# Kernel optimization log

Hardware: AMD Instinct MI355X
Metric: run time of the kernel (lower is better)

## Reference

```python
"""Hybrid bidirectional encoder trunk: DEPTH pre-norm residual layers over a 2-D token grid.

Even layers: one combined input projection whose columns feed two parallel head groups,
  A = grouped-query attention (per-head RMS-normalised q/k, 2-D axial rotary positions), and
  B = multi-head latent attention (low-rank q and kv latents, decoupled shared rotary key with
      the same 2-D axial rotary scheme). Their head outputs are concatenated and pass through
  one output projection.
Odd layers: C = 2-D neighbourhood attention (clamped min(8,ROWS) x 16 window, keys/values
  gathered per query, learned per-head 2-D relative position bias).
Every layer is followed by a squared-ReLU MLP. Final RMSNorm.

Inputs: x (BATCH, SEQ, D_MODEL) float32 plus per-layer parameter stacks.
Output: (BATCH, SEQ, D_MODEL).
"""
import jax, jax.numpy as jnp
from jax import lax

D_MODEL = 1024
BATCH = 4
SEQ = 8192
DEPTH = 2

GRID_W = 64
HEAD_DIM = 64
Q_BLOCK = 128
ROPE_THETA = 10000.0
EPS = 1e-6
A_HEADS = 8
A_KV_HEADS = 2
B_HEADS = 8
B_Q_RANK = 384
B_KV_RANK = 256
B_NOPE = 64
B_ROPE = 32
B_V = 64
C_HEADS = 16
C_WIN_ROWS = 8
C_WIN_COLS = 16
D_FF = 4 * D_MODEL

A_Q = A_HEADS * HEAD_DIM
A_KV = A_KV_HEADS * HEAD_DIM
EVEN_SPLITS = (A_Q, A_Q + A_KV, A_Q + 2 * A_KV, A_Q + 2 * A_KV + B_Q_RANK,
               A_Q + 2 * A_KV + B_Q_RANK + B_KV_RANK)
EVEN_IN = A_Q + 2 * A_KV + B_Q_RANK + B_KV_RANK + B_ROPE
MIX_WIDTH = A_HEADS * HEAD_DIM + B_HEADS * B_V
C_WIDTH = C_HEADS * HEAD_DIM
N_EVEN = (DEPTH + 1) // 2
N_ODD = DEPTH // 2


def rmsnorm(x, g):
    xf = x.astype(jnp.float32)
    y = xf * lax.rsqrt(jnp.mean(xf * xf, axis=-1, keepdims=True) + EPS)
    return (y * g.astype(jnp.float32)).astype(x.dtype)


def rope_1d(x, pos):
    d = x.shape[-1]
    inv = ROPE_THETA ** (-jnp.arange(0, d, 2, dtype=jnp.float32) / d)
    ang = pos[:, None] * inv[None, :]
    cos = jnp.cos(ang)[:, None, :].astype(x.dtype)
    sin = jnp.sin(ang)[:, None, :].astype(x.dtype)
    x1, x2 = jnp.split(x, 2, axis=-1)
    return jnp.concatenate([x1 * cos - x2 * sin, x2 * cos + x1 * sin], axis=-1)


def axial_rope(x, row, col):
    xr, xc = jnp.split(x, 2, axis=-1)
    return jnp.concatenate([rope_1d(xr, row), rope_1d(xc, col)], axis=-1)


def block_attention(q, k, v, scale):
    """Bidirectional softmax attention swept over 128-query blocks.
    q: (B,S,Hq,D) k: (B,S,Hkv,D) v: (B,S,Hkv,Dv) -> (B,S,Hq,Dv)."""
    b, s, hq, d = q.shape
    hkv = k.shape[2]
    g = hq // hkv
    nblk = s // Q_BLOCK
    qb = q.reshape(b, nblk, Q_BLOCK, hkv, g, d).transpose(1, 0, 3, 4, 2, 5)
    kt = k.transpose(0, 2, 1, 3)
    vt = v.transpose(0, 2, 1, 3)

    def one(qblk):
        sc = jnp.einsum('bkgqd,bksd->bkgqs', qblk, kt).astype(jnp.float32) * scale
        p = jax.nn.softmax(sc, axis=-1).astype(vt.dtype)
        return jnp.einsum('bkgqs,bksd->bkgqd', p, vt)

    o = lax.map(one, qb)
    return o.transpose(1, 0, 4, 2, 3, 5).reshape(b, s, hq, -1)


def hybrid_attention(h, w_in, a_q_norm, a_k_norm, b_q_norm, b_w_uq, b_kv_norm, b_w_ukv,
                     w_out, row, col):
    b, s, _ = h.shape
    z = h @ w_in
    qa, ka, va, cq, ckv, kr = jnp.split(z, EVEN_SPLITS, axis=-1)
    qa = axial_rope(rmsnorm(qa.reshape(b, s, A_HEADS, HEAD_DIM), a_q_norm), row, col)
    ka = axial_rope(rmsnorm(ka.reshape(b, s, A_KV_HEADS, HEAD_DIM), a_k_norm), row, col)
    va = va.reshape(b, s, A_KV_HEADS, HEAD_DIM)
    oa = block_attention(qa, ka, va, HEAD_DIM ** -0.5)
    qb = (rmsnorm(cq, b_q_norm) @ b_w_uq).reshape(b, s, B_HEADS, B_NOPE + B_ROPE)
    q_nope, q_rope = jnp.split(qb, (B_NOPE,), axis=-1)
    q_rope = axial_rope(q_rope, row, col)
    kvb = (rmsnorm(ckv, b_kv_norm) @ b_w_ukv).reshape(b, s, B_HEADS, B_NOPE + B_V)
    k_nope, vb = jnp.split(kvb, (B_NOPE,), axis=-1)
    k_rope = axial_rope(kr[:, :, None, :], row, col)
    q_full = jnp.concatenate([q_nope, q_rope], axis=-1)
    k_full = jnp.concatenate([k_nope, jnp.broadcast_to(k_rope, (b, s, B_HEADS, B_ROPE))], axis=-1)
    ob = block_attention(q_full, k_full, vb, (B_NOPE + B_ROPE) ** -0.5)
    mixed = jnp.concatenate([oa.reshape(b, s, -1), ob.reshape(b, s, -1)], axis=-1)
    return mixed @ w_out


def neighbourhood_attention(h, w_qkv, rpb, w_out):
    b, s, _ = h.shape
    rows = s // GRID_W
    wr = min(C_WIN_ROWS, rows)
    wc = C_WIN_COLS
    nblk = s // Q_BLOCK
    q, k, v = jnp.split(h @ w_qkv, 3, axis=-1)
    q = q.reshape(b, s, C_HEADS, HEAD_DIM).transpose(0, 2, 1, 3)
    k = k.reshape(b, s, C_HEADS, HEAD_DIM).transpose(0, 2, 1, 3)
    v = v.reshape(b, s, C_HEADS, HEAD_DIM).transpose(0, 2, 1, 3)
    t = jnp.arange(s, dtype=jnp.int32)
    qr, qc = t // GRID_W, t % GRID_W
    rs = jnp.clip(qr - wr // 2, 0, rows - wr)
    cs = jnp.clip(qc - wc // 2, 0, GRID_W - wc)
    kr = rs[:, None, None] + jnp.arange(wr, dtype=jnp.int32)[None, :, None]
    kc = cs[:, None, None] + jnp.arange(wc, dtype=jnp.int32)[None, None, :]
    idx = (kr * GRID_W + kc).reshape(s, wr * wc)
    ridx = jnp.broadcast_to(kr - qr[:, None, None] + (C_WIN_ROWS - 1), (s, wr, wc)).reshape(s, -1)
    cidx = jnp.broadcast_to(kc - qc[:, None, None] + (C_WIN_COLS - 1), (s, wr, wc)).reshape(s, -1)
    qbk = q.reshape(b, C_HEADS, nblk, Q_BLOCK, HEAD_DIM).transpose(2, 0, 1, 3, 4)
    blk = lambda a: a.reshape(nblk, Q_BLOCK, -1)
    scale = HEAD_DIM ** -0.5

    def one(args):
        qblk, iblk, rblk, cblk = args
        kg = jnp.take(k, iblk, axis=2)
        vg = jnp.take(v, iblk, axis=2)
        bias = rpb[:, rblk, cblk].astype(jnp.float32)
        sc = jnp.einsum('bhqd,bhqkd->bhqk', qblk, kg).astype(jnp.float32) * scale + bias[None]
        p = jax.nn.softmax(sc, axis=-1).astype(vg.dtype)
        return jnp.einsum('bhqk,bhqkd->bhqd', p, vg)

    o = lax.map(one, (qbk, blk(idx), blk(ridx), blk(cidx)))
    o = o.transpose(1, 0, 3, 2, 4).reshape(b, s, C_WIDTH)
    return o @ w_out


def sq_relu_mlp(h, w_up, w_down):
    u = jax.nn.relu(h @ w_up)
    return (u * u) @ w_down


def setup_inputs(seed: int = 0) -> dict:
    key = jax.random.key(seed)
    ks = jax.random.split(key, 20)

    def w(k, shape, fan_in):
        return jax.random.normal(k, shape, jnp.float32) * (fan_in ** -0.5)

    def gain(k, shape):
        return 1.0 + 0.05 * jax.random.normal(k, shape, jnp.float32)

    return {
        "x": jax.random.normal(ks[0], (BATCH, SEQ, D_MODEL), jnp.float32),
        "norm_mix": gain(ks[1], (DEPTH, D_MODEL)),
        "ev_w_in": w(ks[2], (N_EVEN, D_MODEL, EVEN_IN), D_MODEL),
        "ev_a_q_norm": gain(ks[3], (N_EVEN, HEAD_DIM)),
        "ev_a_k_norm": gain(ks[4], (N_EVEN, HEAD_DIM)),
        "ev_b_q_norm": gain(ks[5], (N_EVEN, B_Q_RANK)),
        "ev_b_w_uq": w(ks[6], (N_EVEN, B_Q_RANK, B_HEADS * (B_NOPE + B_ROPE)), B_Q_RANK),
        "ev_b_kv_norm": gain(ks[7], (N_EVEN, B_KV_RANK)),
        "ev_b_w_ukv": w(ks[8], (N_EVEN, B_KV_RANK, B_HEADS * (B_NOPE + B_V)), B_KV_RANK),
        "ev_w_out": w(ks[9], (N_EVEN, MIX_WIDTH, D_MODEL), MIX_WIDTH),
        "od_w_qkv": w(ks[10], (N_ODD, D_MODEL, 3 * C_WIDTH), D_MODEL),
        "od_rpb": 0.1 * jax.random.normal(ks[11], (N_ODD, C_HEADS, 2 * C_WIN_ROWS - 1, 2 * C_WIN_COLS - 1), jnp.float32),
        "od_w_out": w(ks[12], (N_ODD, C_WIDTH, D_MODEL), C_WIDTH),
        "norm_ffn": gain(ks[13], (DEPTH, D_MODEL)),
        "ffn_w_up": w(ks[14], (DEPTH, D_MODEL, D_FF), D_MODEL),
        "ffn_w_down": w(ks[15], (DEPTH, D_FF, D_MODEL), D_FF),
        "final_norm": gain(ks[16], (D_MODEL,)),
    }


def reference(x, norm_mix, ev_w_in, ev_a_q_norm, ev_a_k_norm, ev_b_q_norm, ev_b_w_uq,
              ev_b_kv_norm, ev_b_w_ukv, ev_w_out, od_w_qkv, od_rpb, od_w_out,
              norm_ffn, ffn_w_up, ffn_w_down, final_norm):
    s = x.shape[1]
    t = jnp.arange(s, dtype=jnp.int32)
    row = (t // GRID_W).astype(jnp.float32)
    col = (t % GRID_W).astype(jnp.float32)
    h = x
    for layer in range(DEPTH):
        i = layer // 2
        hn = rmsnorm(h, norm_mix[layer])
        if layer % 2 == 0:
            h = h + hybrid_attention(hn, ev_w_in[i], ev_a_q_norm[i], ev_a_k_norm[i],
                                     ev_b_q_norm[i], ev_b_w_uq[i], ev_b_kv_norm[i],
                                     ev_b_w_ukv[i], ev_w_out[i], row, col)
        else:
            h = h + neighbourhood_attention(hn, od_w_qkv[i], od_rpb[i], od_w_out[i])
        h = h + sq_relu_mlp(rmsnorm(h, norm_ffn[layer]), ffn_w_up[layer], ffn_w_down[layer])
    return rmsnorm(h, final_norm)
```

## Files before the change

kernel.hip:

```cpp
#include <hip/hip_runtime.h>
#include <hip/hip_cooperative_groups.h>
#include <hip/hip_bf16.h>
#include <cstdio>
#include <cstdint>
#include <cmath>
namespace cg = cooperative_groups;
namespace pg8 {
#define PG8_LAS __attribute__((address_space(3)))
typedef unsigned short bf16_t;
typedef short bf16x8 __attribute__((ext_vector_type(8)));
typedef float f32x4 __attribute__((ext_vector_type(4)));
typedef unsigned u32x4 __attribute__((ext_vector_type(4)));
constexpr int BM = 256, BK = 64, HALF = 128, HTB = HALF * BK * 2  , STAGE_BYTES = 8 * HTB, NXCD = 8, WGM = 8;

__host__ __device__ __forceinline__ int lds_byte(int r, int c) { const int st = (r >> 4) * 2 + (c >> 5), rr = r & 15, cc = c & 31, ob = rr * 64 + cc * 2; return st * 1024 + (ob ^ (((ob >> 9) & 1) << 5)); }
__host__ __device__ __forceinline__ void stage_rc(int b, int& R, int& C) { const int st = b / 1024, sb = b % 1024, swz = sb ^ (((sb >> 9) & 1) << 5); R = (st >> 1) * 16 + swz / 64; C = (st & 1) * 32 + (swz % 64) / 2; }
__host__ __device__ __forceinline__ int perm32(int rho) { const int n = rho >> 4, i = rho & 15; return 8 * (i >> 2) + 4 * n + (i & 3); }

struct Unit { int pm, pn; };
struct Gemm { const bf16_t* A; const bf16_t* Bt; int M, N, K; };

struct StaticOrder {
    int nM, nN, nwg, G, c, rep = 1;
    __host__ __device__ void init(int M, int N, int G_, int c_) { nM = M / BM; nN = N / BM; nwg = nM * nN; G = G_; c = c_; }
// ... 195 lines not shown
            PG8_LDB(B1, 0, 1); PG8_STAGE(PG8_SB(0, 0), b2, voffB);
            PG8_BAR; PG8_WAIT_L(0); PG8_MMA(0, 1, At, B1); PG8_BAR;
            PG8_LDA(At, 0, 1); PG8_STAGE(PG8_SA(0, 0), a2, voffA);
            PG8_BAR; PG8_WAIT_L(0); PG8_MMA(1, 0, At, B0); PG8_BAR; PG8_SCHED;
            PG8_STAGE(PG8_SB(0, 1), b2 + hstep, voffB);
            PG8_WAIT_V(6); PG8_BAR; PG8_MMA(1, 1, At, B1); PG8_BAR;
            PG8_LDB(B0, 1, 0); PG8_SCHED; PG8_LDA(At, 1, 0); PG8_STAGE(PG8_SA(0, 1), a2 + hstep, voffA);
            PG8_WAIT_L(8); PG8_BAR; PG8_WAIT_L(0); PG8_MMA(0, 0, At, B0); PG8_BAR; PG8_SCHED;
            PG8_LDB(B1, 1, 1); PG8_STAGE(PG8_SB(1, 0), b3, voffB);
            PG8_BAR; PG8_WAIT_L(0); PG8_MMA(0, 1, At, B1); PG8_BAR;
            PG8_LDA(At, 1, 1); PG8_STAGE(PG8_SA(1, 0), a3, voffA);
            PG8_BAR; PG8_WAIT_L(0); PG8_MMA(1, 0, At, B0); PG8_BAR; PG8_SCHED;
            PG8_STAGE(PG8_SB(1, 1), b3 + hstep, voffB);
            PG8_WAIT_V(6); PG8_BAR; PG8_MMA(1, 1, At, B1); PG8_BAR;
            }
        }
        if constexpr (ALIGN_EPI) { if (wr == 0) PG8_BAR; }
        if constexpr (!Epi::AFTER_DRAIN) { E(acc, cur, wr, wc, fr, fq); S.done(cur); }
        if (!has_next) break;
#pragma unroll
        for (int a = 0; a < 2; ++a)
#pragma unroll
            for (int b = 0; b < 2; ++b)
#pragma unroll
                for (int m = 0; m < 4; ++m)
#pragma unroll
                    for (int n = 0; n < 2; ++n) acc[a][b][m][n] = (f32x4){0.f, 0.f, 0.f, 0.f};
        cur = nxt; cA = nA; cB = nB; ++ui;
        if constexpr (ALIGN_EPI) { if (wr == 1) PG8_BAR; }
    }
    PG8_WAIT_V(0);
    if constexpr (!ALIGN_EPI) { if (wr == 0) PG8_BAR; }
    PG8_BAR;
    if constexpr (Epi::AFTER_DRAIN) { E.fused(acc, cur, wr, wc, fr, fq, lds, wid, lane); S.done(cur); }
#undef PG8_SA
#undef PG8_SB
#undef PG8_STAGE
#undef PG8_LDA
#undef PG8_LDB
#undef PG8_MMA
#undef PG8_WAIT_V
#undef PG8_WAIT_L
#undef PG8_BAR
#undef PG8_SCHED
}
}
namespace att {
using bf16x8 = __attribute__((ext_vector_type(8))) short;
using s16x4 = __attribute__((ext_vector_type(4))) short;
using f32x16 = __attribute__((ext_vector_type(16))) float;
using u32x4 = __attribute__((ext_vector_type(4))) unsigned;
typedef unsigned short bf16_t;
#define ALAS __attribute__((address_space(3)))
constexpr int KSLOT = 12288, VSLOT = 8192;
constexpr int NSLOT = 4;
constexpr int L_K = 0, L_V = NSLOT * KSLOT, L_WS = L_V + NSLOT * VSLOT, L_OST = L_WS + 8 * 64 * 4, L_RPB = L_OST + 8 * 4096, L_END = L_RPB + 2048;
constexpr float THR = 8.f;
constexpr float LOG2E = 1.4426950408889634f;
struct Desc { const bf16_t *Q0, *Q1, *K0, *K1, *V; bf16_t* O; int q0p, q1p, k0p, k1p, vp, op; };
struct Next { const bf16_t *K0, *K1, *V; int k0p, k1p, vp; long rowbase; int tlo, thi, dqk; };

__device__ __forceinline__ int crow(int r, int hi) { return (r & 3) + 8 * (r >> 2) + 4 * hi; }
typedef float f32x2_t __attribute__((ext_vector_type(2))); typedef __bf16 bf16x2_t __attribute__((ext_vector_type(2)));
__device__ __forceinline__ unsigned cvtpk_s(float lo, float hi) { f32x2_t v = {lo, hi}; bf16x2_t b = __builtin_convertvector(v, bf16x2_t); return __builtin_bit_cast(unsigned, b); }
__device__ __forceinline__ float bf2f(short s) { return __uint_as_float(((unsigned)(unsigned short)s) << 16); }
typedef short v4i16_t __attribute__((ext_vector_type(4)));
__device__ __forceinline__ s16x4 vtr(const ALAS unsigned char* p) { return __builtin_bit_cast(s16x4, __builtin_amdgcn_ds_read_tr16_b64_v4i16((ALAS v4i16_t*)p)); }
__device__ __forceinline__ void dma16(const void* g, ALAS unsigned char* l) { unsigned keep; const unsigned dst = (unsigned)__builtin_amdgcn_readfirstlane((int)(unsigned)(uintptr_t)l);
    asm volatile("s_mov_b32 %0, m0\n\ts_mov_b32 m0, %2\n\ts_nop 0\n\tglobal_load_lds_dwordx4 %1, off\n\ts_mov_b32 m0, %0" : "=&s"(keep) : "v"(g), "s"(dst) : "memory"); }
__device__ __forceinline__ float xhalf_max(float m) { auto rr = __builtin_amdgcn_permlane32_swap(__float_as_uint(m), __float_as_uint(m), false, false); return fmaxf(__uint_as_float(rr[0]), __uint_as_float(rr[1])); }
__device__ __forceinline__ float xhalf_sum(float m) { auto rr = __builtin_amdgcn_permlane32_swap(__float_as_uint(m), __float_as_uint(m), false, false); return __uint_as_float(rr[0]) + __uint_as_float(rr[1]); }
__device__ __forceinline__ void sincos_acc(float x, float& s, float& c) {
    const float k = rintf(x * 0.6366197723675814f);
    float r = fmaf(-k, 1.5707962513e+00f, x); r = fmaf(-k, 7.5497894159e-08f, r); r = fmaf(-k, 5.3903029534e-15f, r);
    const int q = ((int)k) & 3; const float r2 = r * r;
    const float sp = r + r * r2 * (-1.6666654611e-1f + r2 * (8.3321608736e-3f + r2 * (-1.9515295891e-4f)));
    const float cp = 1.f + r2 * (-0.5f + r2 * (4.166664568298827e-2f + r2 * (-1.388731625493765e-3f + r2 * 2.443315711809948e-5f)));
    const float s0 = (q & 1) ? cp : sp, c0 = (q & 1) ? sp : cp;
    s = (q & 2) ? -s0 : s0; c = ((q + 1) & 2) ? -c0 : c0;
}

template <int DQK, int MODE, int HALF = -1>
__device__ __forceinline__ void unit(const Desc& d, long rowbase, int q0, int tlo, int thi, const float* rpb_h, ALAS unsigned char* shm, bool pre, bool has_next, const Next& nx) {
    constexpr int ND = DQK / 16;
#define N0(r) ((HALF != 1) || (r) >= 12)
#define N1(r) ((HALF != 0) || (r) < 4)
#define NKG(kg) ((kg) == 0 ? (HALF != 1) : (kg) == 3 ? (HALF != 0) : true)
    const int tid = threadIdx.x, lane = tid & 63, r32 = lane & 31, hi = lane >> 5;
    const int wid = __builtin_amdgcn_readfirstlane(tid >> 6);
    ALAS float* wsf = (ALAS float*)(shm + L_WS) + wid * 64;
    ALAS float* rpbs = (ALAS float*)(shm + L_RPB);
    const bf16_t* ksrc0 = d.K0 + (rowbase + lane) * (long)d.k0p + wid * 8;
    const bf16_t* ksrc1 = d.K1 + (rowbase + lane) * (long)d.k1p + (wid & 3) * 8;
    const bf16_t* vsrc = d.V + (rowbase + 16 * (wid & 3) + (lane >> 2)) * (long)d.vp + (wid >> 2) * 32 + (lane & 3) * 8;
#define ATT_ISSUE_K(t, koff) do { \
        dma16(ksrc0 + (long)(t) * 64 * d.k0p, shm + L_K + (koff) + wid * 1024); \
        if (DQK == 96) { dma16(ksrc1 + (long)(t) * 64 * d.k1p, shm + L_K + (koff) + (8 + (wid & 3)) * 1024); } } while (0)
#define ATT_ISSUE_V(t, voff) dma16(vsrc + (long)(t) * 64 * d.vp, shm + L_V + (voff) + wid * 1024)
#define ATT_WAITBAR() asm volatile("s_waitcnt vmcnt(0) lgkmcnt(0)\n\ts_barrier" ::: "memory")
    if (!pre) {
    ATT_ISSUE_K(tlo, 0); ATT_ISSUE_V(tlo, 0);
    if (tlo + 1 <= thi) { ATT_ISSUE_K(tlo + 1, KSLOT); ATT_ISSUE_V(tlo + 1, VSLOT); }
    if (tlo + 2 <= thi) { ATT_ISSUE_K(tlo + 2, 2 * KSLOT); ATT_ISSUE_V(tlo + 2, 2 * VSLOT); }
    }
    const int tq = q0 + wid * 32 + r32;
    if (MODE == 1) { for (int i = tid; i < 15 * 32; i += 512) { const int dr = i >> 5, j = i & 31; rpbs[i] = (j < 31) ? rpb_h[dr * 31 + j] * LOG2E : -INFINITY; } }
    bf16x8 qr[ND];
    { const bf16_t* qp = d.Q0 + (rowbase + tq) * (long)d.q0p + hi * 8;
#pragma unroll
      for (int d0 = 0; d0 < 4; ++d0) qr[d0] = *(const bf16x8*)(qp + d0 * 16); }
    if constexpr (DQK == 96) {
        const bf16_t* qp = d.Q1 + (rowbase + tq) * (long)d.q1p + hi * 8;
#pragma unroll
        for (int dd = 0; dd < 2; ++dd) {
            const bf16x8 raw = *(const bf16x8*)(qp + dd * 16); const u32x4 w = __builtin_bit_cast(u32x4, raw); u32x4 pw;
#pragma unroll
            for (int j = 0; j < 4; ++j) pw[j] = (unsigned)__shfl_xor((int)w[j], 32);
            const bf16x8 par = __builtin_bit_cast(bf16x8, pw);
            const float pos = (dd == 0) ? (float)(tq >> 6) : (float)(tq & 63);
            float ov[8];
#pragma unroll
            for (int e = 0; e < 8; ++e) { const float inv = exp2f(-(float)e * (13.287712379549449f / 8.0f)); float s, c; sincos_acc(pos * inv, s, c);
                const float x = bf2f(raw[e]), y = bf2f(par[e]); ov[e] = hi == 0 ? x * c - y * s : x * c + y * s; }
            u32x4 o4; o4.x = cvtpk_s(ov[0], ov[1]); o4.y = cvtpk_s(ov[2], ov[3]); o4.z = cvtpk_s(ov[4], ov[5]); o4.w = cvtpk_s(ov[6], ov[7]);
            qr[4 + dd] = __builtin_bit_cast(bf16x8, o4);
        }
    }
    float mhat = 0.f, l_reg = 0.f; f32x16 o[2]; o[0] = f32x16{}; o[1] = f32x16{}; f32x16 negm = f32x16{};
    bool first = true;
    const int qrow = tq >> 6, qc = tq & 63;
    const int wrow = __builtin_amdgcn_readfirstlane(qrow);
    const int rs = min(max(wrow - 4, 0), 120);
    const int cs = min(max(qc - 8, 0), 48);
    unsigned co[32];
    if (MODE == 1) {
#pragma unroll
        for (int r = 0; r < 16; ++r) { const int kc = crow(r, hi), kc1 = kc + 32;
            co[r] = (((unsigned)(kc - cs) < 16u) ? (unsigned)(kc - qc + 15) : 31u) * 4u; co[16 + r] = (((unsigned)(kc1 - cs) < 16u) ? (unsigned)(kc1 - qc + 15) : 31u) * 4u; }
    }
    const unsigned tb_addr = (unsigned)(uintptr_t)(shm + L_RPB);
#define ATT_KRD(KOFF) do { const ALAS unsigned char* ka_ = shm + L_K + (KOFF) + hi * 1024 + r32 * 16; \
        _Pragma("unroll") for (int d0 = 0; d0 < ND; ++d0) { kf[2 * d0] = *(const ALAS bf16x8*)(ka_ + d0 * 2048); kf[2 * d0 + 1] = *(const ALAS bf16x8*)(ka_ + d0 * 2048 + 512); } } while (0)
#define ATT_QK2(P0, P1, d0) do { if ((d0) == 0) { P0 = __builtin_amdgcn_mfma_f32_32x32x16_bf16(kf[0], qr[0], negm, 0, 0, 0); P1 = __builtin_amdgcn_mfma_f32_32x32x16_bf16(kf[1], qr[0], negm, 0, 0, 0); } \
            else { P0 = __builtin_amdgcn_mfma_f32_32x32x16_bf16(kf[2 * (d0)], qr[d0], P0, 0, 0, 0); P1 = __builtin_amdgcn_mfma_f32_32x32x16_bf16(kf[2 * (d0) + 1], qr[d0], P1, 0, 0, 0); } } while (0)
#define ATT_QKM(P0, P1) do { _Pragma("unroll") for (int d0 = 0; d0 < ND; ++d0) ATT_QK2(P0, P1, d0); } while (0)
#define ATT_VRD(VOFF) do { const ALAS unsigned char* va_ = shm + L_V + (VOFF) + ((lane >> 4) & 1) * 32 + (lane & 3) * 8 + (4 * hi + ((lane & 15) >> 2)) * 64; \
        _Pragma("unroll") for (int kg = 0; kg < 4; ++kg) _Pragma("unroll") for (int dh = 0; dh < 2; ++dh) if (NKG(kg)) { \
            vf[(kg * 2 + dh) * 2] = vtr(va_ + dh * 4096 + kg * 1024); vf[(kg * 2 + dh) * 2 + 1] = vtr(va_ + dh * 4096 + kg * 1024 + 512); } } while (0)
#define ATT_VWAIT() do {} while (0)
#define ATT_VF(kg, dh) ((bf16x8){vf[((kg) * 2 + (dh)) * 2][0], vf[((kg) * 2 + (dh)) * 2][1], vf[((kg) * 2 + (dh)) * 2][2], vf[((kg) * 2 + (dh)) * 2][3], vf[((kg) * 2 + (dh)) * 2 + 1][0], vf[((kg) * 2 + (dh)) * 2 + 1][1], vf[((kg) * 2 + (dh)) * 2 + 1][2], vf[((kg) * 2 + (dh)) * 2 + 1][3]})
#define ATT_ACTIVE(t) ((MODE == 0) || ((t) >= rs && (t) <= rs + 7))
    const unsigned kaddr0 = (unsigned)(uintptr_t)(shm + L_K) + hi * 1024 + r32 * 16;
    const unsigned vaddr0 = (unsigned)(uintptr_t)(shm + L_V) + ((lane >> 4) & 1) * 32 + (lane & 3) * 8 + (4 * hi + ((lane & 15) >> 2)) * 64;
    bf16x8 kf[2 * ND]; s16x4 vf[16];
    f32x16 p0 = f32x16{}, p1 = f32x16{};
    u32x4 pw[4] = {};
#define ATT_KEEP_PV() do { asm volatile("" :: "v"(pw[0]), "v"(pw[1]), "v"(pw[2]), "v"(pw[3])); \
        asm volatile("" :: "v"(vf[0]), "v"(vf[1]), "v"(vf[2]), "v"(vf[3]), "v"(vf[4]), "v"(vf[5]), "v"(vf[6]), "v"(vf[7]), "v"(vf[8]), "v"(vf[9]), "v"(vf[10]), "v"(vf[11]), "v"(vf[12]), "v"(vf[13]), "v"(vf[14]), "v"(vf[15])); } while (0)
#define ATT_KEEP_K() do { if constexpr (ND == 4) asm volatile("" :: "v"(kf[0]), "v"(kf[1]), "v"(kf[2]), "v"(kf[3]), "v"(kf[4]), "v"(kf[5]), "v"(kf[6]), "v"(kf[7])); \
        else asm volatile("" :: "v"(kf[0]), "v"(kf[1]), "v"(kf[2]), "v"(kf[3]), "v"(kf[4]), "v"(kf[5]), "v"(kf[6]), "v"(kf[7]), "v"(kf[8 % (2 * ND)]), "v"(kf[9 % (2 * ND)]), "v"(kf[10 % (2 * ND)]), "v"(kf[11 % (2 * ND)])); } while (0)
    ATT_WAITBAR();
    for (int t = tlo; t <= thi; ++t) {
        const int buf = (t - tlo) & 3;
        if (t + 3 <= thi) { ATT_ISSUE_K(t + 3, ((buf + 3) & 3) * KSLOT); ATT_ISSUE_V(t + 3, ((buf + 3) & 3) * VSLOT); }
        const bool act = ATT_ACTIVE(t);
        if (act) { ATT_KRD(buf * KSLOT); ATT_QKM(p0, p1); if (MODE == 0) ATT_VRD(buf * VSLOT); }
        __builtin_amdgcn_sched_barrier(0);
        if (act) {
            if (MODE == 1) {
                float bb[32];
                const ALAS unsigned char* rb = shm + L_RPB + (t - wrow + 7) * 128;
#pragma unroll
                for (int e = 0; e < 16; ++e) { bb[e] = N0(e) ? *(const ALAS float*)(rb + co[e]) : 0.f; bb[16 + e] = N1(e) ? *(const ALAS float*)(rb + co[16 + e]) : 0.f; }
#pragma unroll
                for (int e = 0; e < 16; ++e) { if (N0(e)) p0[e] += bb[e]; if (N1(e)) p1[e] += bb[16 + e]; }
                ATT_VRD(buf * VSLOT);
            }
            float rm0 = -INFINITY, rm1 = -INFINITY;
#pragma unroll
            for (int r = 0; r < 16; r += 2) { if (N0(r)) rm0 = fmaxf(fmaxf(rm0, p0[r]), p0[r + 1]); if (N1(r)) rm1 = fmaxf(fmaxf(rm1, p1[r]), p1[r + 1]); }
            float rm = fmaxf(rm0, rm1);
            rm = xhalf_max(rm);
            if (first || __any(rm > THR)) {
                const float dl = first ? rm : fmaxf(rm, 0.f);
                mhat += dl;
#pragma unroll
                for (int r = 0; r < 16; ++r) { if (N0(r)) p0[r] -= dl; if (N1(r)) p1[r] -= dl; negm[r] = -mhat; }
                if (!first) { const float f = exp2f(-dl); l_reg *= f; if (hi == 0) wsf[r32] = f;
#pragma unroll
                    for (int r = 0; r < 16; ++r) { const float fr_ = wsf[crow(r, hi)]; o[0][r] *= fr_; o[1][r] *= fr_; } }
                first = false;
            }
            float sa0 = 0.f, sa1 = 0.f, sa2 = 0.f, sa3 = 0.f;
#pragma unroll
            for (int r = 0; r < 16; r += 4) { if (N0(r)) { p0[r] = __builtin_amdgcn_exp2f(p0[r]); p0[r + 1] = __builtin_amdgcn_exp2f(p0[r + 1]); p0[r + 2] = __builtin_amdgcn_exp2f(p0[r + 2]); p0[r + 3] = __builtin_amdgcn_exp2f(p0[r + 3]);
                sa0 += p0[r]; sa1 += p0[r + 1]; sa2 += p0[r + 2]; sa3 += p0[r + 3]; } else { p0[r] = 0.f; p0[r + 1] = 0.f; p0[r + 2] = 0.f; p0[r + 3] = 0.f; } }
#pragma unroll
            for (int j = 0; j < 4; ++j) { pw[0][j] = cvtpk_s(p0[2 * j], p0[2 * j + 1]); pw[1][j] = cvtpk_s(p0[8 + 2 * j], p0[8 + 2 * j + 1]); }
            ATT_VWAIT();
#pragma unroll
            for (int kg = 0; kg < 2; ++kg)
#pragma unroll
                for (int dh = 0; dh < 2; ++dh) if (NKG(kg)) o[dh] = __builtin_amdgcn_mfma_f32_32x32x16_bf16(__builtin_bit_cast(bf16x8, pw[kg]), ATT_VF(kg, dh), o[dh], 0, 0, 0);
            __builtin_amdgcn_sched_barrier(0);
#pragma unroll
            for (int r = 0; r < 16; r += 4) { if (N1(r)) { p1[r] = __builtin_amdgcn_exp2f(p1[r]); p1[r + 1] = __builtin_amdgcn_exp2f(p1[r + 1]); p1[r + 2] = __builtin_amdgcn_exp2f(p1[r + 2]); p1[r + 3] = __builtin_amdgcn_exp2f(p1[r + 3]);
                sa0 += p1[r]; sa1 += p1[r + 1]; sa2 += p1[r + 2]; sa3 += p1[r + 3]; } else { p1[r] = 0.f; p1[r + 1] = 0.f; p1[r + 2] = 0.f; p1[r + 3] = 0.f; } }
            l_reg += (sa0 + sa1) + (sa2 + sa3);
#pragma unroll
            for (int j = 0; j < 4; ++j) { pw[2][j] = cvtpk_s(p1[2 * j], p1[2 * j + 1]); pw[3][j] = cvtpk_s(p1[8 + 2 * j], p1[8 + 2 * j + 1]); }
#pragma unroll
            for (int kg = 2; kg < 4; ++kg)
#pragma unroll
                for (int dh = 0; dh < 2; ++dh) if (NKG(kg)) o[dh] = __builtin_amdgcn_mfma_f32_32x32x16_bf16(__builtin_bit_cast(bf16x8, pw[kg]), ATT_VF(kg, dh), o[dh], 0, 0, 0);
        }
        if (t + 3 <= thi) { if constexpr (DQK == 96) asm volatile("s_waitcnt vmcnt(6) lgkmcnt(0)\n\ts_barrier" ::: "memory"); else asm volatile("s_waitcnt vmcnt(4) lgkmcnt(0)\n\ts_barrier" ::: "memory"); }
        else ATT_WAITBAR();
    }
#undef ATT_KEEP_PV
#undef ATT_KEEP_K
#undef ATT_KRD
#undef ATT_QK2
#undef ATT_QKM
#undef ATT_VRD
#undef ATT_VWAIT
#undef ATT_VF
#undef ATT_QK
#undef ATT_ACTIVE
#undef N0
#undef N1
#undef NKG
    if (has_next) {
        const bf16_t* nk0 = nx.K0 + (nx.rowbase + lane) * (long)nx.k0p + wid * 8;
        const bf16_t* nk1 = nx.K1 + (nx.rowbase + lane) * (long)nx.k1p + (wid & 3) * 8;
        const bf16_t* nv = nx.V + (nx.rowbase + 16 * (wid & 3) + (lane >> 2)) * (long)nx.vp + (wid >> 2) * 32 + (lane & 3) * 8;
#pragma unroll
        for (int i = 0; i < 3; ++i) if (nx.tlo + i <= nx.thi) {
            dma16(nk0 + (long)(nx.tlo + i) * 64 * nx.k0p, shm + L_K + i * KSLOT + wid * 1024);
            if (nx.dqk == 96) dma16(nk1 + (long)(nx.tlo + i) * 64 * nx.k1p, shm + L_K + i * KSLOT + (8 + (wid & 3)) * 1024);
            dma16(nv + (long)(nx.tlo + i) * 64 * nx.vp, shm + L_V + i * VSLOT + wid * 1024); }
    }
    l_reg = xhalf_sum(l_reg);
    if (hi == 0) wsf[32 + r32] = l_reg;
    float rli[16];
#pragma unroll
    for (int r = 0; r < 16; ++r) rli[r] = 1.0f / wsf[32 + crow(r, hi)];
    bf16_t* Ow = d.O + (rowbase + q0 + wid * 32) * (long)d.op;
    { ALAS bf16_t* stg = (ALAS bf16_t*)(shm + L_OST) + wid * 2048;
#pragma unroll
      for (int r = 0; r < 16; ++r) { const int orow = crow(r, hi);
#pragma unroll
          for (int dh = 0; dh < 2; ++dh) stg[orow * 64 + dh * 32 + r32] = (bf16_t)(cvtpk_s(o[dh][r] * rli[r], 0.f) & 0xffffu); }
      asm volatile("s_waitcnt lgkmcnt(0)" ::: "memory");
#pragma unroll
      for (int i = 0; i < 4; ++i) { const int row = i * 8 + (lane >> 3), ch = lane & 7; const u32x4 v = *(const ALAS u32x4*)(stg + row * 64 + ch * 8); *(u32x4*)(Ow + (long)row * d.op + ch * 8) = v; } }
    asm volatile("s_waitcnt lgkmcnt(0)\n\ts_barrier" ::: "memory");
#undef ATT_ISSUE_K
#undef ATT_ISSUE_V
#undef ATT_WAITBAR
}
}

namespace attn_ex {
using bf16=__hip_bfloat16;
using bf16x8=__attribute__((ext_vector_type(8)))short;
using s16x4=__attribute__((ext_vector_type(4)))short;
using f32x16=__attribute__((ext_vector_type(16)))float;
using u32x4=__attribute__((ext_vector_type(4)))unsigned;
constexpr int SEQ=8192,D=64;
constexpr int NW=8,QBLK=32,QB=QBLK*NW,KVBLK=64,NQB=SEQ/QB;
constexpr int ATTN_UNIT_ROWS=QB;
__device__ __forceinline__ int crow(int r,int hi){return (r&3)+8*(r>>2)+4*hi;}
#define SBAR() __builtin_amdgcn_sched_barrier(0)
__device__ __forceinline__ void cmask(f32x16&p0,f32x16&p1,int jb,int qrel,int hi){
  const float NEG=-INFINITY; int kb=64*jb+4*hi;
  #pragma unroll
  for(int r=0;r<16;++r){int kv=kb+(r&3)+8*(r>>2); if(kv>qrel)p0[r]=NEG; if(kv+32>qrel)p1[r]=NEG;}
}

constexpr int NSLOT=3, SLOTB=8192;
constexpr int LDS_K=0, LDS_V=NSLOT*SLOTB, LDS_WS=2*NSLOT*SLOTB, LDS_OST=LDS_WS+NW*64*4, LDS_BYTES=LDS_OST+NW*4096;
constexpr float C2=0.125f*1.4426950408889634f;
__device__ __forceinline__ void glds16(const void*gsrc,unsigned lds_dst){unsigned keep;
  asm volatile("s_mov_b32 %0, m0\n\ts_mov_b32 m0, %2\n\ts_nop 0\n\tglobal_load_lds_dwordx4 %1, off\n\ts_mov_b32 m0, %0":"=&s"(keep):"v"(gsrc),"s"(lds_dst):"memory");}
__device__ __forceinline__ float max3f(float a,float b,float c){float r;asm("v_max3_f32 %0, %1, %2, %3":"=v"(r):"v"(a),"v"(b),"v"(c));return r;}
__device__ __forceinline__ float max2f(float a,float b){float r;asm("v_max_f32_e32 %0, %1, %2":"=v"(r):"v"(a),"v"(b));return r;}
__device__ __forceinline__ float fadd_s(float a,float b){float r;asm("v_add_f32_e32 %0, %1, %2":"=v"(r):"v"(a),"v"(b));return r;}
__device__ __forceinline__ float fsub_s(float a,float b){float r;asm("v_sub_f32_e32 %0, %1, %2":"=v"(r):"v"(a),"v"(b));return r;}
typedef float f32x2_t __attribute__((ext_vector_type(2))); typedef __bf16 bf16x2_t __attribute__((ext_vector_type(2)));
__device__ __forceinline__ unsigned cvtpk_s(float lo,float hi){f32x2_t v={lo,hi};bf16x2_t b=__builtin_convertvector(v,bf16x2_t);return __builtin_bit_cast(unsigned,b);}
// ... 385 lines not shown
    SBAR(); pv(o,vb0+sl_cur,PAF(0),PAF(1),PAF(2),PAF(3)); }
  #undef PKW
  #undef PAF
  #undef VFR
  #undef PIN
  #undef MX3
  #undef GAPA
  #undef GAPB
  #undef EX
  #undef VRD
  #undef KRD
  #undef STEP
  #undef ENDW
  {auto rr=__builtin_amdgcn_permlane32_swap(__float_as_uint(l_reg),__float_as_uint(l_reg),false,false);l_reg=__uint_as_float(rr[0])+__uint_as_float(rr[1]);}
  if(hi==0)wsf[32+r32]=l_reg;asm volatile("s_waitcnt lgkmcnt(0)":::"memory");
  float rli[16];
  #pragma unroll
  for(int r=0;r<16;++r)rli[r]=__builtin_amdgcn_rcpf(wsf[32+crow(r,hi)]);
  bf16*Ow=Ob+(long)(wid*QBLK)*OP;
  { bf16*stg=(bf16*)(shm+LDS_OST)+wid*2048;
    #pragma unroll
    for(int r=0;r<16;++r){const int orow=crow(r,hi);
      #pragma unroll
      for(int d0=0;d0<2;++d0)stg[orow*64+d0*32+r32]=__float2bfloat16(o[d0][r]*rli[r]);}
    asm volatile("s_waitcnt lgkmcnt(0)":::"memory");
    #pragma unroll
    for(int i=0;i<4;++i){const int row=i*8+(lane>>3),ch=lane&7; const u32x4 v=*(const u32x4*)(stg+row*64+ch*8); ATTN_STORE16(Ow+(long)row*OP+ch*8,v);} }
  asm volatile("s_waitcnt lgkmcnt(0)\n\ts_barrier":::"memory");
  #undef DMA_K
  #undef DMA_KN
  #undef DMA_R
  #undef DMA_V
  #undef CMASK
  #undef START
  #undef RESC
  #undef ROT
}
constexpr int ATTN_LDS_BYTES=LDS_BYTES;
#undef SBAR
#undef WAIT_BAR
}

constexpr int NWAVES = 8;
constexpr int M = 32768, D = 1024, SEQ = 8192, NB = 4, FF = 4096, NIN = 1440, NINP = 1536;
constexpr size_t MiB = 1u << 20;
constexpr size_t WS_PART = 2 * MiB;
constexpr size_t WS_WIN = 18 * MiB, WS_WUQ = 21 * MiB, WS_WUKV = 22 * MiB, WS_WO0 = 23 * MiB, WS_WUP0 = 25 * MiB, WS_WDN0 = 33 * MiB;
constexpr size_t WS_WQKV = 41 * MiB, WS_WO1 = 47 * MiB, WS_WUP1 = 49 * MiB, WS_WDN1 = 57 * MiB;
constexpr size_t WS_HB = 66 * MiB;
constexpr size_t WS_U = 130 * MiB;
constexpr size_t WS_Z = 130 * MiB, WS_MIX = 130 * MiB, WS_QA = 226 * MiB, WS_KA = 258 * MiB, WS_VA = 266 * MiB, WS_CQ = 274 * MiB, WS_CKV = 298 * MiB, WS_KR = 314 * MiB, WS_QB = 316 * MiB, WS_KVB = 386 * MiB;
constexpr size_t WS_QKV = 130 * MiB, WS_O1 = 322 * MiB;
constexpr size_t WS_END = 450 * MiB;
constexpr int LDS_BYTES = 135168;
static_assert(att::L_END <= 131072, "attention LDS");

#define LAS __attribute__((address_space(3)))
typedef unsigned short bf16;
typedef unsigned v4u __attribute__((ext_vector_type(4)));
typedef float f32x4 __attribute__((ext_vector_type(4)));
#define LDS_WAIT() asm volatile("s_waitcnt lgkmcnt(0)" ::: "memory")

__device__ __forceinline__ float wave_sum(float v) {
#pragma unroll
    for (int o = 1; o < 64; o <<= 1) v += __shfl_xor(v, o);
    return v;
}
__device__ __forceinline__ unsigned pk2(float lo, float hi) { return pg8::cvt_pk_bf16(lo, hi); }
__device__ __forceinline__ void transpose_item(const float* W, const float* gain, int K, int N, bf16* WT, LAS float* scr, int item, int lane, bool headperm = false) {
    const int nblk = N / 32, kb = item / nblk, nb = item % nblk, k0 = 64 * kb, n0 = 32 * nb;
#pragma unroll 8
    for (int i = 0; i < 32; ++i) { const int kk = 2 * i + (lane >> 5); const float g = gain ? gain[k0 + kk] : 1.f; scr[kk * 33 + (lane & 31)] = W[(size_t)(k0 + kk) * N + n0 + (lane & 31)] * g; }
    LDS_WAIT(); asm volatile("" ::: "memory");
    const int c = lane & 7;
#pragma unroll
    for (int j = 0; j < 4; ++j) { const int n = (lane >> 3) + 8 * j; const LAS float* s = scr + (8 * c) * 33 + n;
        v4u o; o.x = pk2(s[0 * 33], s[1 * 33]); o.y = pk2(s[2 * 33], s[3 * 33]); o.z = pk2(s[4 * 33], s[5 * 33]); o.w = pk2(s[6 * 33], s[7 * 33]);
        int nn = n0 + n; if (headperm && nn < 768) { const int d = nn & 63, hh = (nn >> 6) & 3; nn = (nn & ~255) + 128 * (d >> 5) + 32 * hh + (d & 31); }
        *(v4u*)(WT + (size_t)nn * K + k0 + 8 * c) = o; }
    LDS_WAIT(); asm volatile("" ::: "memory");
}

#define XB_TMO      128
#define XB_XCNT(j)  (256  + 64 * (j))
#define XB_XSUB(j)  (1280 + 64 * (j))
#define XB_XGEN(j)  (2304 + 64 * (j))
#define XB_TOP      3328
#define XB_TOPGEN   3392
#define XCD_BAR_WORDS 3456
#define XB_SPIN_CAP (1u << 22)

__device__ __forceinline__ unsigned xb_ld(unsigned* p)              { return __hip_atomic_load(p, __ATOMIC_RELAXED, __HIP_MEMORY_SCOPE_AGENT); }
__device__ __forceinline__ unsigned xb_add(unsigned* p, unsigned v) { return __hip_atomic_fetch_add(p, v, __ATOMIC_RELAXED, __HIP_MEMORY_SCOPE_AGENT); }
__device__ __forceinline__ unsigned xb_xcc_id() { return (unsigned)__builtin_amdgcn_s_getreg((3 << 11) | 20) & 0xFu; }
#define XB_SPIN(cond, bar) do { unsigned _sp = 0; while (cond) { __builtin_amdgcn_s_sleep(1); \
    if ((++_sp & 255u) == 0u) { if (xb_ld(&(bar)[XB_TMO])) break; if (_sp > XB_SPIN_CAP) { atomicAdd(&(bar)[XB_TMO], 1u); break; } } } } while (0)

struct XcdBarrier {
    unsigned* bar; unsigned x;
    volatile LAS unsigned* st;
};

__device__ __forceinline__ XcdBarrier xcd_barrier_post(unsigned* bar, volatile LAS unsigned* st) {
    XcdBarrier b; b.bar = bar; b.x = xb_xcc_id(); b.st = st;
    if (threadIdx.x == 0) (void)xb_add(&bar[XB_XCNT(b.x)], 1u);
    return b;
}
__device__ __forceinline__ void xcd_barrier_complete(unsigned* bar, unsigned x, unsigned& nloc, unsigned& nx) {
    const unsigned G = gridDim.x * gridDim.y * gridDim.z;
    unsigned sum, cnt, mine, sp = 0u;
    for (;;) {
        sum = 0u; cnt = 0u; mine = 0u;
#pragma unroll
        for (unsigned j = 0; j < 16; ++j) { const unsigned c = xb_ld(&bar[XB_XCNT(j)]); sum += c; cnt += (c > 0u) ? 1u : 0u; mine = (j == x) ? c : mine; }
        if (sum == G) break;
        __builtin_amdgcn_s_sleep(1);
        if ((++sp & 255u) == 0u) { if (xb_ld(&bar[XB_TMO])) break; if (sp > XB_SPIN_CAP) { atomicAdd(&bar[XB_TMO], 1u); break; } }
    }
    nloc = mine > 0u ? mine : 1u; nx = cnt > 0u ? cnt : 1u;
}

__device__ __forceinline__ void xcd_barrier(const XcdBarrier& b) {
    asm volatile("s_waitcnt vmcnt(0)" ::: "memory");
    __syncthreads();
    if (threadIdx.x == 0) {
        unsigned* bar = b.bar;
        __builtin_amdgcn_s_waitcnt(0);
        unsigned nloc = b.st[0], nx = b.st[1];
        if (nloc == 0u) { xcd_barrier_complete(bar, b.x, nloc, nx); b.st[0] = nloc; b.st[1] = nx; }
        const unsigned old = xb_add(&bar[XB_XSUB(b.x)], 1u);
        const unsigned gen = old / nloc;
        if (old + 1u == (gen + 1u) * nloc) {
            __builtin_amdgcn_fence(__ATOMIC_RELEASE, "agent");
            asm volatile("s_waitcnt vmcnt(0)" ::: "memory");
            (void)xb_add(&bar[XB_TOP], 1u);
        }
        { const unsigned want = (gen + 1u) * nx; XB_SPIN(xb_ld(&bar[XB_TOP]) < want, bar); }
        __builtin_amdgcn_fence(__ATOMIC_ACQUIRE, "agent");
        asm volatile("s_waitcnt vmcnt(0)" ::: "memory");
    }
    __syncthreads();
}

struct Args { const float* in[17]; float* out; unsigned char* ws; int ph_lo, ph_hi; };

__device__ __forceinline__ void ld8(const bf16* p, float (&v)[8]) { const v4u w = *(const v4u*)p;
#pragma unroll
    for (int j = 0; j < 4; ++j) { v[2 * j] = __uint_as_float(w[j] << 16); v[2 * j + 1] = __uint_as_float(w[j] & 0xffff0000u); } }
__device__ __forceinline__ void up8(const v4u w, float (&v)[8]) {
#pragma unroll
    for (int j = 0; j < 4; ++j) { v[2 * j] = __uint_as_float(w[j] << 16); v[2 * j + 1] = __uint_as_float(w[j] & 0xffff0000u); } }
__device__ __forceinline__ void st8(bf16* p, const float (&v)[8]) { v4u o; o.x = pk2(v[0], v[1]); o.y = pk2(v[2], v[3]); o.z = pk2(v[4], v[5]); o.w = pk2(v[6], v[7]); *(v4u*)p = o; }

__device__ __forceinline__ void head_norm_rope(float (&v)[8], const float* gain, int j, int prow, int pcol, float scale, const float* tc, const float* ts) {
    float ss = 0.f;
#pragma unroll
    for (int e = 0; e < 8; ++e) ss += v[e] * v[e];
    ss += __shfl_xor(ss, 1); ss += __shfl_xor(ss, 2); ss += __shfl_xor(ss, 4);
    const float rstd = 1.0f / sqrtf(ss * (1.0f / 64.0f) + pg8::NORM_EPS);
    const int pos = (j < 4) ? prow : pcol; const int o16 = pos * 16 + (j & 1) * 8;
    const f32x4 c0 = *(const f32x4*)(tc + o16), c1 = *(const f32x4*)(tc + o16 + 4), s0 = *(const f32x4*)(ts + o16), s1 = *(const f32x4*)(ts + o16 + 4);
    const f32x4 g0 = *(const f32x4*)(gain + j * 8), g1 = *(const f32x4*)(gain + j * 8 + 4);
#pragma unroll
    for (int e = 0; e < 8; ++e) {
        const float g = e < 4 ? g0[e & 3] : g1[e & 3], c = e < 4 ? c0[e & 3] : c1[e & 3], s = e < 4 ? s0[e & 3] : s1[e & 3];
        const float y = v[e] * rstd * g; const float py = __shfl_xor(y, 2);
        v[e] = (((j & 2) == 0) ? y * c - py * s : y * c + py * s) * scale;
    }
}

__global__ void __launch_bounds__(NWAVES * 64, 2) fwd_kernel(Args args) {
    extern __shared__ __attribute__((aligned(16))) unsigned char lds[];
    cg::grid_group grid = cg::this_grid();
    LAS unsigned char* L = (LAS unsigned char*)lds;
    const int tid = threadIdx.x, lane = tid & 63, wave = __builtin_amdgcn_readfirstlane(tid >> 6);
    const int G = gridDim.x; const int bx = blockIdx.x;
    const int vcu = (G % 8 == 0) ? (bx % 8) * (G / 8) + bx / 8 : bx;
    const int gw = vcu * NWAVES + wave, NGW = G * NWAVES;
    unsigned char* ws = args.ws;
    const float* x = args.in[0]; float* out = args.out;
    float* PART = (float*)(ws + WS_PART);
#define PARTN(k) (PART + (size_t)(k) * M * 16)
    bf16 *HB = (bf16*)(ws + WS_HB), *U = (bf16*)(ws + WS_U), *Z = (bf16*)(ws + WS_Z), *MIX = (bf16*)(ws + WS_MIX);
    bf16 *QA = (bf16*)(ws + WS_QA), *KA = (bf16*)(ws + WS_KA), *VA = (bf16*)(ws + WS_VA), *CQ = (bf16*)(ws + WS_CQ), *CKV = (bf16*)(ws + WS_CKV), *KR = (bf16*)(ws + WS_KR);
    bf16 *QB = (bf16*)(ws + WS_QB), *KVB = (bf16*)(ws + WS_KVB), *QKV = (bf16*)(ws + WS_QKV), *O1 = (bf16*)(ws + WS_O1);
    bf16 *WIN = (bf16*)(ws + WS_WIN), *WUQ = (bf16*)(ws + WS_WUQ), *WUKV = (bf16*)(ws + WS_WUKV), *WO0 = (bf16*)(ws + WS_WO0), *WUP0 = (bf16*)(ws + WS_WUP0), *WDN0 = (bf16*)(ws + WS_WDN0);
    bf16 *WQKV = (bf16*)(ws + WS_WQKV), *WO1 = (bf16*)(ws + WS_WO1), *WUP1 = (bf16*)(ws + WS_WUP1), *WDN1 = (bf16*)(ws + WS_WDN1);
    const int lo = args.ph_lo, hi = args.ph_hi;
    float* TAC = (float*)(ws + MiB); float* TAS = TAC + 2048; float* TBC = TAS + 2048; float* TBS = TBC + 1024;
    volatile LAS unsigned* MISC = (volatile LAS unsigned*)(L + 131072);
    if (tid < 2) MISC[tid] = 0u;
    __syncthreads();
    unsigned* BARW = (unsigned*)(ws + 8192);
    XcdBarrier xbar; xbar.bar = BARW; xbar.x = 0; xbar.st = MISC;
#ifndef PROBE_PHASE
#define PROBE_PHASE -1
#endif
#define IN(k) (lo <= (k) && (k) < hi)
#define REPS(k) ((PROBE_PHASE == (k)) ? 2 : 1)
#define SEAM(k) do { if (IN(k) && IN((k) + 1)) { if ((k) == 0) { grid.sync(); xbar = xcd_barrier_post(BARW, MISC); } else xcd_barrier(xbar); } } while (0)
    constexpr float C2A = 0.125f * att::LOG2E;
    constexpr float C2B = 0.10206207261596577f * att::LOG2E;

    if (IN(0)) {
        if (bx == 0) for (int i = tid; i < XCD_BAR_WORDS; i += NWAVES * 64) BARW[i] = 0u;
        LAS float* scr = (LAS float*)(L + wave * 16384);
        constexpr int I0 = 16 * 45, I1 = 6 * 24, I2 = 4 * 32, I3 = 16 * 32, I4 = 16 * 128, I5 = 64 * 32, I6 = 16 * 96, I7 = 16 * 32, I8 = I4, I9 = I5;
        constexpr int NITEMS = I0 + I1 + I2 + I3 + I4 + I5 + I6 + I7 + I8 + I9;
        for (int it = gw; it < NITEMS; it += NGW) {
            int r = it;
            if (r < I0) { transpose_item(args.in[2], args.in[1], D, NIN, WIN, scr, r, lane, true); continue; } r -= I0;
            if (r < I1) { transpose_item(args.in[6], args.in[5], 384, 768, WUQ, scr, r, lane); continue; } r -= I1;
            if (r < I2) { transpose_item(args.in[8], args.in[7], 256, 1024, WUKV, scr, r, lane); continue; } r -= I2;
            if (r < I3) { transpose_item(args.in[9], nullptr, D, D, WO0, scr, r, lane); continue; } r -= I3;
            if (r < I4) { transpose_item(args.in[14], args.in[13], D, FF, WUP0, scr, r, lane); continue; } r -= I4;
            if (r < I5) { transpose_item(args.in[15], nullptr, FF, D, WDN0, scr, r, lane); continue; } r -= I5;
            if (r < I6) { transpose_item(args.in[10], args.in[1] + D, D, 3 * D, WQKV, scr, r, lane); continue; } r -= I6;
            if (r < I7) { transpose_item(args.in[12], nullptr, D, D, WO1, scr, r, lane); continue; } r -= I7;
            if (r < I8) { transpose_item(args.in[14] + (size_t)D * FF, args.in[13] + D, D, FF, WUP1, scr, r, lane); continue; } r -= I8;
            transpose_item(args.in[15] + (size_t)FF * D, nullptr, FF, D, WDN1, scr, r, lane);
        }
        for (int i = bx * 512 + tid; i < 128 * 16; i += G * 512) { const int pos = i >> 4, f = i & 15; float s, c; att::sincos_acc((float)pos * exp2f(-(float)f * (13.287712379549449f / 16.0f)), s, c); TAC[i] = c; TAS[i] = s; }
        for (int i = bx * 512 + tid; i < 128 * 8; i += G * 512) { const int pos = i >> 3, f = i & 7; float s, c; att::sincos_acc((float)pos * exp2f(-(float)f * (13.287712379549449f / 8.0f)), s, c); TBC[i] = c; TBS[i] = s; }
        { v4u* p = (v4u*)(WIN + (size_t)NIN * D); const int n16 = (NINP - NIN) * D * 2 / 16; for (int i = bx * 512 + tid; i < n16; i += G * 512) p[i] = (v4u){0u, 0u, 0u, 0u}; }
        for (int m = gw; m < M; m += NGW) {
            const f32x4* xr = (const f32x4*)(x + (size_t)m * D) + lane; f32x4 v[4]; float s = 0.f;
#pragma unroll
            for (int j = 0; j < 4; ++j) { v[j] = xr[64 * j]; s += (v[j].x * v[j].x + v[j].y * v[j].y) + (v[j].z * v[j].z + v[j].w * v[j].w); }
            s = wave_sum(s);
            unsigned long long* o8 = (unsigned long long*)(HB + (size_t)m * D) + lane;
#pragma unroll
            for (int j = 0; j < 4; ++j) o8[64 * j] = (unsigned long long)pk2(v[j].x, v[j].y) | ((unsigned long long)pk2(v[j].z, v[j].w) << 32);
            if (lane < 16) PARTN(0)[(size_t)m * 16 + lane] = (lane == 0) ? s : 0.f;
        }
    }
    SEAM(0);
    if (IN(1)) {
        pg8::Gemm g{HB, WIN, M, NINP, D}; pg8::StaticOrder S; S.init(M, NINP, G, bx); S.rep = REPS(1);
        pg8::EpiIn E{PARTN(0), QA, KA, VA, CQ, CKV, KR, PARTN(5), PARTN(6), args.in[3], args.in[4], TAC, TAS, TBC, TBS, C2A};
        pg8::gemm_phase<pg8::EpiIn, pg8::StaticOrder, true, true>(L, g, S, E);
    }
    SEAM(1);
    if (IN(3)) {
// ... 125 lines not shown
```

Baseline: 3.324 ms.

## Deepen neighbourhood-attention K/V prefetch to six slots and use hierarchical barrier release

Shrinks the K slot to 8 KiB and raises the LDS ring to six K/V slots, so five tiles are prefetched ahead instead of three. The main loop is specialised to the neighbourhood mode, stepping over the eight window rows with a relaxed vmcnt wait. It also changes the cross-XCD barrier so waiters spin on a per-XCD generation word instead of all polling the top counter. Total LDS use rises, and the static_assert forbids the 96-wide key path in this loop, which could lower occupancy or break other modes.

```diff
diff --git a/kernel.hip b/kernel.hip
--- a/kernel.hip
+++ b/kernel.hip
@@ -271,9 +271,9 @@
 using u32x4 = __attribute__((ext_vector_type(4))) unsigned;
 typedef unsigned short bf16_t;
 #define ALAS __attribute__((address_space(3)))
-constexpr int KSLOT = 12288, VSLOT = 8192;
-constexpr int NSLOT = 4;
-constexpr int L_K = 0, L_V = NSLOT * KSLOT, L_WS = L_V + NSLOT * VSLOT, L_OST = L_WS + 8 * 64 * 4, L_RPB = L_OST + 8 * 4096, L_END = L_RPB + 2048;
+constexpr int KSLOT = 8192, VSLOT = 8192;
+constexpr int NSLOT = 6;
+constexpr int L_K = 0, L_V = NSLOT * KSLOT, L_WS = L_V + NSLOT * VSLOT, L_RPB = L_WS + 8 * 64 * 4, L_OST = L_RPB + 2048, L_END = L_OST + 8 * 4096;
 constexpr float THR = 8.f;
 constexpr float LOG2E = 1.4426950408889634f;
 struct Desc { const bf16_t *Q0, *Q1, *K0, *K1, *V; bf16_t* O; int q0p, q1p, k0p, k1p, vp, op; };
@@ -319,8 +319,8 @@
 #define ATT_WAITBAR() asm volatile("s_waitcnt vmcnt(0) lgkmcnt(0)\n\ts_barrier" ::: "memory")
     if (!pre) {
     ATT_ISSUE_K(tlo, 0); ATT_ISSUE_V(tlo, 0);
-    if (tlo + 1 <= thi) { ATT_ISSUE_K(tlo + 1, KSLOT); ATT_ISSUE_V(tlo + 1, VSLOT); }
-    if (tlo + 2 <= thi) { ATT_ISSUE_K(tlo + 2, 2 * KSLOT); ATT_ISSUE_V(tlo + 2, 2 * VSLOT); }
+#pragma unroll
+    for (int i = 1; i < 5; ++i) if (tlo + i <= thi) { ATT_ISSUE_K(tlo + i, i * KSLOT); ATT_ISSUE_V(tlo + i, i * VSLOT); }
     }
     const int tq = q0 + wid * 32 + r32;
     if (MODE == 1) { for (int i = tid; i < 15 * 32; i += 512) { const int dr = i >> 5, j = i & 31; rpbs[i] = (j < 31) ? rpb_h[dr * 31 + j] * LOG2E : -INFINITY; } }
@@ -379,10 +379,15 @@
 #define ATT_KEEP_K() do { if constexpr (ND == 4) asm volatile("" :: "v"(kf[0]), "v"(kf[1]), "v"(kf[2]), "v"(kf[3]), "v"(kf[4]), "v"(kf[5]), "v"(kf[6]), "v"(kf[7])); \
         else asm volatile("" :: "v"(kf[0]), "v"(kf[1]), "v"(kf[2]), "v"(kf[3]), "v"(kf[4]), "v"(kf[5]), "v"(kf[6]), "v"(kf[7]), "v"(kf[8 % (2 * ND)]), "v"(kf[9 % (2 * ND)]), "v"(kf[10 % (2 * ND)]), "v"(kf[11 % (2 * ND)])); } while (0)
     ATT_WAITBAR();
-    for (int t = tlo; t <= thi; ++t) {
-        const int buf = (t - tlo) & 3;
-        if (t + 3 <= thi) { ATT_ISSUE_K(t + 3, ((buf + 3) & 3) * KSLOT); ATT_ISSUE_V(t + 3, ((buf + 3) & 3) * VSLOT); }
-        const bool act = ATT_ACTIVE(t);
+    static_assert(MODE == 1, "this unit is the neighbourhood one: step j of a wave = its j-th window row");
+    int islot = 5;
+    for (int j = 0; j < 8; ++j) {
+        const int t = rs + j;
+        const int rel = t - tlo; const int buf = rel >= 6 ? rel - 6 : rel;
+        const bool issued = tlo + j + 5 <= thi;
+        if (issued) { ATT_ISSUE_K(tlo + j + 5, islot * KSLOT); ATT_ISSUE_V(tlo + j + 5, islot * VSLOT); }
+        islot = (islot == 5) ? 0 : islot + 1;
+        const bool act = true;
         if (act) { ATT_KRD(buf * KSLOT); ATT_QKM(p0, p1); if (MODE == 0) ATT_VRD(buf * VSLOT); }
         __builtin_amdgcn_sched_barrier(0);
         if (act) {
@@ -433,7 +438,7 @@
 #pragma unroll
                 for (int dh = 0; dh < 2; ++dh) if (NKG(kg)) o[dh] = __builtin_amdgcn_mfma_f32_32x32x16_bf16(__builtin_bit_cast(bf16x8, pw[kg]), ATT_VF(kg, dh), o[dh], 0, 0, 0);
         }
-        if (t + 3 <= thi) { if constexpr (DQK == 96) asm volatile("s_waitcnt vmcnt(6) lgkmcnt(0)\n\ts_barrier" ::: "memory"); else asm volatile("s_waitcnt vmcnt(4) lgkmcnt(0)\n\ts_barrier" ::: "memory"); }
+        if (issued) asm volatile("s_waitcnt vmcnt(2) lgkmcnt(0)\n\ts_barrier" ::: "memory");
         else ATT_WAITBAR();
     }
 #undef ATT_KEEP_PV
@@ -454,7 +459,7 @@
         const bf16_t* nk1 = nx.K1 + (nx.rowbase + lane) * (long)nx.k1p + (wid & 3) * 8;
         const bf16_t* nv = nx.V + (nx.rowbase + 16 * (wid & 3) + (lane >> 2)) * (long)nx.vp + (wid >> 2) * 32 + (lane & 3) * 8;
 #pragma unroll
-        for (int i = 0; i < 3; ++i) if (nx.tlo + i <= nx.thi) {
+        for (int i = 0; i < 5; ++i) if (nx.tlo + i <= nx.thi) {
             dma16(nk0 + (long)(nx.tlo + i) * 64 * nx.k0p, shm + L_K + i * KSLOT + wid * 1024);
             if (nx.dqk == 96) dma16(nk1 + (long)(nx.tlo + i) * 64 * nx.k1p, shm + L_K + i * KSLOT + (8 + (wid & 3)) * 1024);
             dma16(nv + (long)(nx.tlo + i) * 64 * nx.vp, shm + L_V + i * VSLOT + wid * 1024); }
@@ -946,8 +951,8 @@
 constexpr size_t WS_Z = 130 * MiB, WS_MIX = 130 * MiB, WS_QA = 226 * MiB, WS_KA = 258 * MiB, WS_VA = 266 * MiB, WS_CQ = 274 * MiB, WS_CKV = 298 * MiB, WS_KR = 314 * MiB, WS_QB = 316 * MiB, WS_KVB = 386 * MiB;
 constexpr size_t WS_QKV = 130 * MiB, WS_O1 = 322 * MiB;
 constexpr size_t WS_END = 450 * MiB;
-constexpr int LDS_BYTES = 135168;
-static_assert(att::L_END <= 131072, "attention LDS");
+constexpr int LDS_BYTES = 143360;
+static_assert(att::L_END <= 139264, "attention LDS");
 
 #define LAS __attribute__((address_space(3)))
 typedef unsigned short bf16;
@@ -1027,11 +1032,18 @@
         if (old + 1u == (gen + 1u) * nloc) {
             __builtin_amdgcn_fence(__ATOMIC_RELEASE, "agent");
             asm volatile("s_waitcnt vmcnt(0)" ::: "memory");
-            (void)xb_add(&bar[XB_TOP], 1u);
+            const unsigned og = xb_add(&bar[XB_TOP], 1u);
+            const unsigned tg = og / nx;
+            if (og + 1u == (tg + 1u) * nx) xb_add(&bar[XB_TOPGEN], 1u);
+            else XB_SPIN(xb_ld(&bar[XB_TOPGEN]) == tg, bar);
+            __builtin_amdgcn_fence(__ATOMIC_ACQUIRE, "agent");
+            xb_add(&bar[XB_XGEN(b.x)], 1u);
+            asm volatile("s_waitcnt vmcnt(0)" ::: "memory");
+        } else {
+            XB_SPIN(xb_ld(&bar[XB_XGEN(b.x)]) == gen, bar);
+            __builtin_amdgcn_fence(__ATOMIC_ACQUIRE, "agent");
+            asm volatile("s_waitcnt vmcnt(0)" ::: "memory");
         }
-        { const unsigned want = (gen + 1u) * nx; XB_SPIN(xb_ld(&bar[XB_TOP]) < want, bar); }
-        __builtin_amdgcn_fence(__ATOMIC_ACQUIRE, "agent");
-        asm volatile("s_waitcnt vmcnt(0)" ::: "memory");
     }
     __syncthreads();
 }
@@ -1082,7 +1094,7 @@
     bf16 *WQKV = (bf16*)(ws + WS_WQKV), *WO1 = (bf16*)(ws + WS_WO1), *WUP1 = (bf16*)(ws + WS_WUP1), *WDN1 = (bf16*)(ws + WS_WDN1);
     const int lo = args.ph_lo, hi = args.ph_hi;
     float* TAC = (float*)(ws + MiB); float* TAS = TAC + 2048; float* TBC = TAS + 2048; float* TBS = TBC + 1024;
-    volatile LAS unsigned* MISC = (volatile LAS unsigned*)(L + 131072);
+    volatile LAS unsigned* MISC = (volatile LAS unsigned*)(L + 139264);
     if (tid < 2) MISC[tid] = 0u;
     __syncthreads();
     unsigned* BARW = (unsigned*)(ws + 8192);
```

Result: no change. 3.278 ms (-1.4%).
